# Performance work log

Measured on AMD Instinct MI355X. Metric: run time of the kernel, lower is better.

The kernel has to match this reference:

```python
import math
import jax
import jax.numpy as jnp
from jax import lax

D_MODEL = 1024
BATCH = 2
SEQ = 8192
DEPTH = 4
DEC_BATCH = 128
DEC_SEQ = 1
PAST_LEN = 8192

M_HEADDIM = 64
M_HEADS = D_MODEL // M_HEADDIM
M_INNER = M_HEADS * M_HEADDIM
M_GROUPS = 4
M_STATE = 128
CONV_W = 4
CONV_DIM = M_INNER + 2 * M_GROUPS * M_STATE
CHUNK = 128
DT_MIN = 0.001
DT_MAX = 0.1
S5_WIDTH = D_MODEL
S5_GSIZE = 16
S5_GROUPS = S5_WIDTH // S5_GSIZE
S5_STATE = 64
HEAD_DIM = 64
A_HEADS = D_MODEL // HEAD_DIM
KV_HEADS = 4
Q_PER_KV = A_HEADS // KV_HEADS
ROT_DIM = HEAD_DIM // 4
ROPE_THETA = 500000.0
WINDOW = 128
D_FF = 4 * D_MODEL
N_BRANCH = 3
EPS = 1e-6
WIN_BUF = min(WINDOW, PAST_LEN)

OFF_Z = 0
OFF_XBC = OFF_Z + M_INNER
OFF_DT = OFF_XBC + CONV_DIM
OFF_U = OFF_DT + M_HEADS
OFF_Q = OFF_U + S5_WIDTH
OFF_K = OFF_Q + A_HEADS * HEAD_DIM
OFF_V = OFF_K + KV_HEADS * HEAD_DIM
OFF_G = OFF_V + KV_HEADS * HEAD_DIM
IN_COLS = OFF_G + N_BRANCH * D_MODEL


def _rmsnorm(x, w):
    xf = x.astype(jnp.float32)
    y = xf * lax.rsqrt(jnp.mean(xf * xf, axis=-1, keepdims=True) + EPS)
    return (y * w.astype(jnp.float32)).astype(x.dtype)


def _rope(x, pos):
    half = ROT_DIM // 2
    inv_freq = jnp.exp(-(2.0 * jnp.arange(half, dtype=jnp.float32) / ROT_DIM) * math.log(ROPE_THETA))
    ang = pos.astype(jnp.float32)[:, None] * inv_freq[None, :]
    cos = jnp.cos(ang)[None, :, None, :]
    sin = jnp.sin(ang)[None, :, None, :]
    xf = x.astype(jnp.float32)
    x1 = xf[..., :half]
    x2 = xf[..., half:ROT_DIM]
    out = jnp.concatenate([x1 * cos - x2 * sin, x2 * cos + x1 * sin, xf[..., ROT_DIM:]], axis=-1)
    return out.astype(x.dtype)


def _causal_conv(xbc, buf, conv_w, conv_b):
    full = jnp.concatenate([buf.astype(xbc.dtype), xbc], axis=1)
    out = lax.conv_general_dilated(full, conv_w[:, None, :].astype(xbc.dtype), window_strides=(1,),
                                   padding='VALID', dimension_numbers=('NWC', 'WIO', 'NWC'),
                                   feature_group_count=CONV_DIM)
    return jax.nn.silu(out + conv_b.astype(xbc.dtype)), full[:, -(CONV_W - 1):]


def _ssd(x, dt, a_log, bm, cm, d_skip, h0):
    bsz, L = x.shape[0], x.shape[1]
    q = CHUNK if L % CHUNK == 0 else L
    nc = L // q
    hpg = M_HEADS // M_GROUPS
    A = -jnp.exp(a_log).reshape(M_GROUPS, hpg)
    xc = x.reshape(bsz, nc, q, M_GROUPS, hpg, M_HEADDIM)
    dtc = dt.reshape(bsz, nc, q, M_GROUPS, hpg)
    bc = bm.reshape(bsz, nc, q, M_GROUPS, M_STATE)
    cc = cm.reshape(bsz, nc, q, M_GROUPS, M_STATE)
    acum = jnp.cumsum(dtc * A, axis=2)
    acum_h = jnp.moveaxis(acum, 2, -1)
    seg = acum_h[..., :, None] - acum_h[..., None, :]
    causal = jnp.tril(jnp.ones((q, q), dtype=bool))
    decay = jnp.exp(jnp.where(causal, seg, -jnp.inf))
    cb = jnp.einsum('bctgn,bcsgn->bcgts', cc, bc)
    xdt = xc * dtc[..., None]
    y_diag = jnp.einsum('bcghts,bcsghp->bctghp', cb[:, :, :, None] * decay, xdt)
    decay_end = jnp.exp(acum[:, :, -1:] - acum)
    states = jnp.einsum('bcsgn,bcsgh,bcsghp->bcghpn', bc, decay_end * dtc, xc)
    chunk_decay = jnp.exp(acum[:, :, -1])

    def step(h, inp):
        st, dec = inp
        return h * dec[..., None, None] + st, h

    h0g = h0.reshape(bsz, M_GROUPS, hpg, M_HEADDIM, M_STATE)
    h_last, h_prev = lax.scan(step, h0g, (jnp.moveaxis(states, 1, 0), jnp.moveaxis(chunk_decay, 1, 0)))
    h_prev = jnp.moveaxis(h_prev, 0, 1)
    y_off = jnp.einsum('bctgn,bcghpn,bctgh->bctghp', cc, h_prev, jnp.exp(acum))
    y = y_diag + y_off + xc * d_skip.reshape(M_GROUPS, hpg)[:, :, None]
    return y.reshape(bsz, L, M_HEADS, M_HEADDIM), h_last.reshape(bsz, M_HEADS, M_HEADDIM, M_STATE)


def _mamba2(z, xbc, dt_raw, conv_buf, h0, conv_w, conv_b, dt_bias, a_log, m_d, m_norm_w):
    f32 = jnp.float32
    bsz, L = z.shape[0], z.shape[1]
    xbc_c, conv_new = _causal_conv(xbc, conv_buf, conv_w, conv_b)
    xbc_c = xbc_c.astype(f32)
    gn = M_GROUPS * M_STATE
    xs = xbc_c[..., :M_INNER].reshape(bsz, L, M_HEADS, M_HEADDIM)
    bm = xbc_c[..., M_INNER:M_INNER + gn].reshape(bsz, L, M_GROUPS, M_STATE)
    cm = xbc_c[..., M_INNER + gn:].reshape(bsz, L, M_GROUPS, M_STATE)
    dt = jax.nn.softplus(dt_raw.astype(f32) + dt_bias.astype(f32))
    y, h_last = _ssd(xs, dt, a_log.astype(f32), bm, cm, m_d.astype(f32), h0.astype(f32))
    y = y.reshape(bsz, L, M_INNER) * jax.nn.silu(z.astype(f32))
    yg = y.reshape(bsz, L, M_GROUPS, M_INNER // M_GROUPS)
    yg = yg * lax.rsqrt(jnp.mean(yg * yg, axis=-1, keepdims=True) + EPS)
    y = yg.reshape(bsz, L, M_INNER) * m_norm_w.astype(f32)
    return y.astype(z.dtype), conv_new, h_last.astype(h0.dtype)


def _s5(u, h0_re, h0_im, lam_re, lam_im, log_step, b_re, b_im, c_re, c_im, d_skip):
    f32 = jnp.float32
    bsz, L = u.shape[0], u.shape[1]
    uf = u.astype(f32).reshape(bsz, L, S5_GROUPS, S5_GSIZE)
    step = jnp.exp(log_step.astype(f32))[:, None]
    lr = lam_re.astype(f32)
    li = lam_im.astype(f32)
    mag = jnp.exp(lr * step)
    ab_re = mag * jnp.cos(li * step)
    ab_im = mag * jnp.sin(li * step)
    den = lr * lr + li * li
    nr = ab_re - 1.0
    ni = ab_im
    f_re = (nr * lr + ni * li) / den
    f_im = (ni * lr - nr * li) / den
    br = b_re.astype(f32)
    bi = b_im.astype(f32)
    bb_re = f_re[..., None] * br - f_im[..., None] * bi
    bb_im = f_re[..., None] * bi + f_im[..., None] * br
    bu_re = jnp.einsum('blgi,gni->blgn', uf, bb_re)
    bu_im = jnp.einsum('blgi,gni->blgn', uf, bb_im)
    a_re = jnp.broadcast_to(ab_re[None, None], (1, L, S5_GROUPS, S5_STATE))
    a_im = jnp.broadcast_to(ab_im[None, None], (1, L, S5_GROUPS, S5_STATE))

    def combine(left, right):
        ar1, ai1, br1, bi1 = left
        ar2, ai2, br2, bi2 = right
        return (ar2 * ar1 - ai2 * ai1, ar2 * ai1 + ai2 * ar1,
                ar2 * br1 - ai2 * bi1 + br2, ar2 * bi1 + ai2 * br1 + bi2)

    p_re, p_im, s_re, s_im = lax.associative_scan(combine, (a_re, a_im, bu_re, bu_im), axis=1)
    hr0 = h0_re.astype(f32)[:, None]
    hi0 = h0_im.astype(f32)[:, None]
    h_re = p_re * hr0 - p_im * hi0 + s_re
    h_im = p_re * hi0 + p_im * hr0 + s_im
    y = (jnp.einsum('gon,blgn->blgo', c_re.astype(f32), h_re)
         - jnp.einsum('gon,blgn->blgo', c_im.astype(f32), h_im))
    y = y + d_skip.astype(f32).reshape(S5_GROUPS, S5_GSIZE) * uf
    y = jax.nn.gelu(y).reshape(bsz, L, S5_WIDTH)
    return y.astype(u.dtype), h_re[:, -1].astype(h0_re.dtype), h_im[:, -1].astype(h0_im.dtype)


def _sink_attend(q, k, v, q_pos, k_pos, sinks):
    s = jnp.einsum('bntkgd,bnskd->bnkgts', q.astype(jnp.float32), k.astype(jnp.float32)) * (HEAD_DIM ** -0.5)
    dpos = q_pos[:, :, None] - k_pos[:, None, :]
    valid = (dpos >= 0) & (dpos <= WINDOW) & (k_pos[:, None, :] >= 0)
    s = jnp.where(valid[None, :, None, None], s, -jnp.inf)
    sink = sinks.astype(jnp.float32).reshape(KV_HEADS, Q_PER_KV)[None, None, :, :, None, None]
    m = jnp.maximum(jnp.max(s, axis=-1, keepdims=True), sink)
    p = jnp.exp(s - m)
    denom = jnp.sum(p, axis=-1, keepdims=True) + jnp.exp(sink - m)
    return jnp.einsum('bnkgts,bnskd->bntkgd', p / denom, v.astype(jnp.float32))


def _attn_prompt(q, k, v, sinks):
    bsz, L = q.shape[0], q.shape[1]
    nb = L // WINDOW
    qb = q.reshape(bsz, nb, WINDOW, KV_HEADS, Q_PER_KV, HEAD_DIM)
    kb = k.reshape(bsz, nb, WINDOW, KV_HEADS, HEAD_DIM)
    vb = v.reshape(bsz, nb, WINDOW, KV_HEADS, HEAD_DIM)
    pad = jnp.zeros_like(kb[:, :1])
    k_ctx = jnp.concatenate([jnp.concatenate([pad, kb[:, :-1]], axis=1), kb], axis=2)
    v_ctx = jnp.concatenate([jnp.concatenate([pad, vb[:, :-1]], axis=1), vb], axis=2)
    q_pos = jnp.arange(L, dtype=jnp.int32).reshape(nb, WINDOW)
    k_pos = (jnp.arange(nb, dtype=jnp.int32)[:, None] - 1) * WINDOW + jnp.arange(2 * WINDOW, dtype=jnp.int32)[None, :]
    o = _sink_attend(qb, k_ctx, v_ctx, q_pos, k_pos, sinks)
    return o.reshape(bsz, L, A_HEADS * HEAD_DIM).astype(q.dtype)


def _attn_sample(q, k, v, k_buf, v_buf, sinks, pos0):
    bsz, T = q.shape[0], q.shape[1]
    k_all = jnp.concatenate([k_buf.astype(k.dtype), k], axis=1)
    v_all = jnp.concatenate([v_buf.astype(v.dtype), v], axis=1)
    qb = q.reshape(bsz, 1, T, KV_HEADS, Q_PER_KV, HEAD_DIM)
    q_pos = (pos0 + jnp.arange(T, dtype=jnp.int32))[None]
    k_pos = (pos0 - WIN_BUF + jnp.arange(WIN_BUF + T, dtype=jnp.int32))[None]
    o = _sink_attend(qb, k_all[:, None], v_all[:, None], q_pos, k_pos, sinks)
    return (o.reshape(bsz, T, A_HEADS * HEAD_DIM).astype(q.dtype),
            k_all[:, -WIN_BUF:], v_all[:, -WIN_BUF:])


def _layer(x, pos0, conv_buf, ssm_h0, s5_h0r, s5_h0i, k_buf, v_buf,
           norm1_w, w_in, conv_w, conv_b, dt_bias, a_log, m_d, m_norm_w, m_proj,
           s5_lam_re, s5_lam_im, s5_log_step, s5_b_re, s5_b_im, s5_c_re, s5_c_im, s5_d, s5_glu_w,
           attn_sinks, attn_o, w_out, norm2_w, mlp_up, mlp_down):
    bsz, L, _ = x.shape
    dty = x.dtype
    h = _rmsnorm(x, norm1_w)
    proj = h @ w_in.astype(dty)
    z = proj[..., OFF_Z:OFF_XBC]
    xbc = proj[..., OFF_XBC:OFF_DT]
    dt_raw = proj[..., OFF_DT:OFF_U]
    u = proj[..., OFF_U:OFF_Q]
    q_raw = proj[..., OFF_Q:OFF_K]
    k_raw = proj[..., OFF_K:OFF_V]
    v_raw = proj[..., OFF_V:OFF_G]
    g_pre = proj[..., OFF_G:]

    y_m, conv_new, ssm_new = _mamba2(z, xbc, dt_raw, conv_buf, ssm_h0, conv_w, conv_b,
# ... rest of the reference not shown
```

## Files before the change

kernel.hip:

```cpp
#include <hip/hip_runtime.h>
#include <hip/hip_cooperative_groups.h>
#include <cstdio>
#include <cstdint>
namespace cg = cooperative_groups;

#define DI __device__ __forceinline__
typedef unsigned short bf16_t;
typedef short bf16x8 __attribute__((ext_vector_type(8)));
typedef float f32x16 __attribute__((ext_vector_type(16)));
typedef float f32x4 __attribute__((ext_vector_type(4)));
#define MFMA32(a, b, c) __builtin_amdgcn_mfma_f32_32x32x16_bf16((a), (b), (c), 0, 0, 0)
#define MFMA16(a, b, c) __builtin_amdgcn_mfma_f32_16x16x32_bf16((a), (b), (c), 0, 0, 0)

#ifndef COOP_MODE
#define COOP_MODE 1
#endif
#ifndef PROBE_DUP
#define PROBE_DUP 0
#endif

constexpr int TP = 16384, TS = 128, T = TP + TS, SEQ = 8192;
constexpr int NIN = 8720, NINP = 8960;
constexpr int SMEM_BYTES = 73728;
constexpr float EPS = 1e-6f;

constexpr size_t OFF_YP = 0;
constexpr size_t OFF_YS = OFF_YP + (size_t)TP * 1024;
constexpr size_t OFF_SSMP = OFF_YS + (size_t)TS * 1024;
constexpr size_t OFF_SSMS = OFF_SSMP + (size_t)4 * 2 * 16 * 64 * 128;
constexpr size_t OFF_CONVP = OFF_SSMS + (size_t)4 * 128 * 16 * 64 * 128;
constexpr size_t OFF_CONVS = OFF_CONVP + (size_t)4 * 2 * 3 * 2048;
constexpr size_t OFF_S5RP = OFF_CONVS + (size_t)4 * 128 * 3 * 2048;
constexpr size_t OFF_S5RS = OFF_S5RP + (size_t)4 * 2 * 64 * 64;
constexpr size_t OFF_S5IP = OFF_S5RS + (size_t)4 * 128 * 64 * 64;
constexpr size_t OFF_S5IS = OFF_S5IP + (size_t)4 * 2 * 64 * 64;
constexpr size_t OFF_KP = OFF_S5IS + (size_t)4 * 128 * 64 * 64;
constexpr size_t OFF_KS = OFF_KP + (size_t)4 * 2 * 128 * 256;
constexpr size_t OFF_VP = OFF_KS + (size_t)4 * 128 * 128 * 256;
constexpr size_t OFF_VS = OFF_VP + (size_t)4 * 2 * 128 * 256;

constexpr size_t WO_IN = 0;
constexpr size_t WO_MPROJ = WO_IN + (size_t)NINP * 1024;
constexpr size_t WO_GLU = WO_MPROJ + (size_t)1024 * 1024;
constexpr size_t WO_ATTNO = WO_GLU + (size_t)2048 * 1024;
constexpr size_t WO_WOUT = WO_ATTNO + (size_t)1024 * 1024;
constexpr size_t WO_UP = WO_WOUT + (size_t)1024 * 1024;
constexpr size_t WO_DOWN = WO_UP + (size_t)4096 * 1024;
constexpr size_t W_LAYER = WO_DOWN + (size_t)4096 * 1024;

constexpr size_t al256(size_t x) { return (x + 255) & ~(size_t)255; }
constexpr size_t SZ1 = (size_t)T * 1024 * 2;
constexpr size_t WS_X = 0;
constexpr size_t WS_H = WS_X + al256((size_t)T * 1024 * 4);
constexpr size_t WS_Z = WS_H + al256(SZ1);
constexpr size_t WS_U = WS_Z + al256(SZ1);
constexpr size_t WS_Q = WS_U + al256(SZ1);
constexpr size_t WS_YM = WS_Q + al256(SZ1);
constexpr size_t WS_YS = WS_YM + al256(SZ1);
constexpr size_t WS_O = WS_YS + al256(SZ1);
constexpr size_t WS_MG = WS_O + al256(SZ1);
constexpr size_t WS_XBC = WS_MG + al256(SZ1);
constexpr size_t WS_XBT = WS_XBC + al256((size_t)T * 2048 * 2);
constexpr size_t WS_BC = WS_XBT + al256((size_t)1536 * TP * 2);
constexpr size_t WS_A2END = WS_XBC + al256((size_t)T * 4096 * 2);
constexpr size_t WS_BCEND = WS_BC + al256((size_t)TP * 1024 * 2);
constexpr size_t WS_K = WS_A2END > WS_BCEND ? WS_A2END : WS_BCEND;
constexpr size_t WS_VT = WS_K + al256((size_t)T * 256 * 2);
constexpr size_t WS_G = WS_VT + al256((size_t)T * 256 * 2);
constexpr size_t WS_DT = WS_G + al256((size_t)T * 3072 * 2);
constexpr size_t WS_ST = WS_DT + al256((size_t)T * 16 * 4);
constexpr size_t WS_CDEC = WS_ST + al256((size_t)2 * 64 * 16 * 64 * 128 * 4);
constexpr size_t WS_S5S = WS_CDEC + al256((size_t)2 * 64 * 16 * 4);
constexpr size_t WS_S5P = WS_S5S + al256((size_t)2 * 128 * 64 * 64 * 2 * 4);
constexpr size_t WS_ROPE = WS_S5P + al256((size_t)4 * 64 * 36 * 64 * 4);
constexpr size_t WS_WT = WS_ROPE + al256((size_t)8193 * 8 * 8);
constexpr size_t WS_BAR = WS_WT + al256((size_t)4 * W_LAYER * 2);
constexpr size_t WS_HP = WS_BAR + al256(4096 * 4);
constexpr size_t WS_TOTAL = WS_HP + al256((size_t)2 * 64 * 16 * 64 * 128 * 2);

struct P {
  const float *x_prompt, *x_sample, *state_ssm, *state_conv, *s5_sre, *s5_sim, *cache_k, *cache_v;
  const float *norm1_w, *w_in, *conv_w, *conv_b, *dt_bias, *a_log, *m_d, *m_norm_w, *m_proj;
  const float *lam_re, *lam_im, *log_step, *b_re, *b_im, *c_re, *c_im, *s5_d, *glu_w;
  const float *sinks, *attn_o, *w_out, *norm2_w, *mlp_up, *mlp_down, *final_w;
  float* out;
  char* ws;
#define WSACC(name, type, off) __device__ __forceinline__ type* name() const { return (type*)(ws + (off)); }
  WSACC(X, float, WS_X) WSACC(H, bf16_t, WS_H) WSACC(Z, bf16_t, WS_Z) WSACC(U, bf16_t, WS_U) WSACC(Q, bf16_t, WS_Q)
  WSACC(YM, bf16_t, WS_YM) WSACC(YS, bf16_t, WS_YS) WSACC(O, bf16_t, WS_O) WSACC(MG, bf16_t, WS_MG)
  WSACC(XBC, bf16_t, WS_XBC) WSACC(XBT, bf16_t, WS_XBT) WSACC(BC, bf16_t, WS_BC) WSACC(A2, bf16_t, WS_XBC)
  WSACC(K, bf16_t, WS_K) WSACC(VT, bf16_t, WS_VT) WSACC(G, bf16_t, WS_G) WSACC(DT, float, WS_DT) WSACC(ST, float, WS_ST)
  WSACC(CDEC, float, WS_CDEC) WSACC(HP, bf16_t, WS_HP) WSACC(S5S, float, WS_S5S) WSACC(S5P, float, WS_S5P) WSACC(ROPE, float2, WS_ROPE) WSACC(Wt, bf16_t, WS_WT)
#undef WSACC
};

typedef float f32x2_t __attribute__((ext_vector_type(2)));
typedef __bf16 bf16x2_t __attribute__((ext_vector_type(2)));
DI unsigned pack2(float a, float b) { const f32x2_t v = {a, b}; return __builtin_bit_cast(unsigned, __builtin_convertvector(v, bf16x2_t)); }
DI bf16_t f2bf(float x) { return (bf16_t)(pack2(x, 0.f) & 0xffffu); }
DI float bf2f(bf16_t b) { return __uint_as_float(((unsigned)b) << 16); }
DI float bflo(unsigned u) { return __uint_as_float(u << 16); }
DI float bfhi(unsigned u) { return __uint_as_float(u & 0xffff0000u); }
DI float silu_f(float x) { return x / (1.f + __expf(-x)); }
DI float sigm_f(float x) { return 1.f / (1.f + __expf(-x)); }
DI float softplus_f(float x) { return x > 20.f ? x : log1pf(expf(x)); }
DI float gelu_tanh(float x) { float y = 0.7978845608028654f * (x + 0.044715f * x * x * x); float t = 1.f - 2.f / (__expf(2.f * y) + 1.f); return 0.5f * x * (1.f + t); }
DI int crow(int i, int lh) { return (i & 3) + 8 * (i >> 2) + 4 * lh; }
DI int launder(int x) { asm volatile("" : "+v"(x)); return x; }
DI int tidx() { int t = __builtin_amdgcn_workitem_id_x(); asm volatile("" : "+v"(t)); return t; }
DI int launder_s(int x) { asm volatile("" : "+s"(x)); return x; }
DI float wave_sum(float v) {
#pragma unroll
  for (int o = 32; o >= 1; o >>= 1) v += __shfl_xor(v, o);
  return v;
}
DI float wave_max(float v) {
#pragma unroll
  for (int o = 32; o >= 1; o >>= 1) v = fmaxf(v, __shfl_xor(v, o));
  return v;
}
DI bf16x8 u4_to_bf8(uint4 v) { return __builtin_bit_cast(bf16x8, v); }
DI void zero16(f32x16& a) {
#pragma unroll
  for (int i = 0; i < 16; ++i) a[i] = 0.f;
}

constexpr int LDT = 40;
constexpr int GNB = 4;
DI void gemm_mainloop(const bf16_t* __restrict__ A, int lda, const bf16_t* __restrict__ B, int ldb, int K,
                      f32x16 (&acc)[2][GNB], char* smem) {
  bf16_t* sa = (bf16_t*)smem;
  bf16_t* sb = sa + 2 * 128 * LDT;
  const int tid = tidx(), lane = tid & 63, w = __builtin_amdgcn_readfirstlane(tid >> 6), wm = w & 1, wn = w >> 1, lr = lane & 31, lh = lane >> 5;
  const int r0 = tid >> 2, ch = (tid & 3) * 8;
  const bf16_t* ap = A + (size_t)r0 * lda + ch;
  const bf16_t* bp = B + (size_t)r0 * ldb + ch;
  uint4 pa0, pa1, pb0, pb1, pb2, pb3;
  uint4 qa0, qa1, qb0, qb1, qb2, qb3;
#define GLOADS(R, k0)                                                                                      \
  R##a0 = *(const uint4*)(ap + (k0)); R##a1 = *(const uint4*)(ap + (size_t)64 * lda + (k0));               \
  R##b0 = *(const uint4*)(bp + (k0)); R##b1 = *(const uint4*)(bp + (size_t)64 * ldb + (k0));               \
  R##b2 = *(const uint4*)(bp + (size_t)128 * ldb + (k0)); R##b3 = *(const uint4*)(bp + (size_t)192 * ldb + (k0));
#define SSTORES(R, bufi)                                                                                   \
  { bf16_t* da = sa + (bufi)*128 * LDT; bf16_t* db = sb + (bufi)*256 * LDT;                                \
    *(uint4*)(da + (r0)*LDT + ch) = R##a0; *(uint4*)(da + (r0 + 64) * LDT + ch) = R##a1;                   \
// ... 48 lines not shown
DI void wtrans_tile(const float* __restrict__ src, int N, int K, bf16_t* __restrict__ dst, int kt, int nt, bool inmap, char* smem) {
  float* s = (float*)smem;
  const int tid = tidx();
  __syncthreads();
  const int nn = tid & 63;
  int sc = nt * 64 + nn;
  if (inmap) sc = win_map(sc);
#pragma unroll
  for (int it = 0; it < 16; ++it) {
    const int kk = it * 4 + (tid >> 6);
    s[kk * 65 + nn] = (sc >= 0) ? src[(size_t)(kt * 64 + kk) * N + sc] : 0.f;
  }
  __syncthreads();
#pragma unroll
  for (int it = 0; it < 16; ++it) {
    const int n2 = it * 4 + (tid >> 6), k2 = tid & 63;
    dst[(size_t)(nt * 64 + n2) * K + kt * 64 + k2] = f2bf(s[k2 * 65 + n2]);
  }
}
DI void prep_weight_job(const P& p, int j, char* smem) {
  const int l = j / 5568; int r = j % 5568;
  bf16_t* wl = p.Wt() + (size_t)l * W_LAYER;
  if (r < 2240) { wtrans_tile(p.w_in + (size_t)l * 1024 * NIN, NIN, 1024, wl + WO_IN, r / 140, r % 140, true, smem); return; }
  r -= 2240;
  if (r < 256) { wtrans_tile(p.m_proj + (size_t)l * 1024 * 1024, 1024, 1024, wl + WO_MPROJ, r / 16, r % 16, false, smem); return; }
  r -= 256;
  if (r < 512) { wtrans_tile(p.glu_w + (size_t)l * 1024 * 2048, 2048, 1024, wl + WO_GLU, r / 32, r % 32, false, smem); return; }
  r -= 512;
  if (r < 256) { wtrans_tile(p.attn_o + (size_t)l * 1024 * 1024, 1024, 1024, wl + WO_ATTNO, r / 16, r % 16, false, smem); return; }
  r -= 256;
  if (r < 256) { wtrans_tile(p.w_out + (size_t)l * 1024 * 1024, 1024, 1024, wl + WO_WOUT, r / 16, r % 16, false, smem); return; }
  r -= 256;
  if (r < 1024) { wtrans_tile(p.mlp_up + (size_t)l * 1024 * 4096, 4096, 1024, wl + WO_UP, r / 64, r % 64, false, smem); return; }
  r -= 1024;
  wtrans_tile(p.mlp_down + (size_t)l * 4096 * 1024, 1024, 4096, wl + WO_DOWN, r / 16, r % 16, false, smem);
}
DI void prep_s5_job(const P& p, int j) {
  const int idx = j * 256 + tidx();
  const int n = idx & 63, g = (idx >> 6) & 63, l = idx >> 12;
  const float step = expf(p.log_step[l * 64 + g]);
  const float lr_ = p.lam_re[(l * 64 + g) * 64 + n], li = p.lam_im[(l * 64 + g) * 64 + n];
  const float mag = expf(lr_ * step);
  const float abr = mag * cosf(li * step), abi = mag * sinf(li * step);
  float aqr = abr, aqi = abi;
#pragma unroll
  for (int q = 0; q < 6; ++q) { const float nr2 = aqr * aqr - aqi * aqi, ni2 = 2.f * aqr * aqi; aqr = nr2; aqi = ni2; }
  const float den = lr_ * lr_ + li * li;
  const float nr = abr - 1.0f, ni = abi;
  const float fre = (nr * lr_ + ni * li) / den, fim = (ni * lr_ - nr * li) / den;
  float* o = p.S5P() + ((size_t)(l * 64 + g) * 36) * 64 + n;
  o[0] = abr; o[64] = abi; o[128] = aqr; o[192] = aqi;
  const float* br = p.b_re + ((size_t)(l * 64 + g) * 64 + n) * 16;
  const float* bi = p.b_im + ((size_t)(l * 64 + g) * 64 + n) * 16;
#pragma unroll
  for (int i = 0; i < 16; ++i) {
    const float b_r = br[i], b_i = bi[i];
    o[(4 + i) * 64] = fre * b_r - fim * b_i;
    o[(20 + i) * 64] = fre * b_i + fim * b_r;
  }
}
DI void prep_rope_job(const P& p, int j) {
  const int idx = j * 256 + tidx();
  if (idx >= 8193 * 8) return;
  const int pos = idx >> 3, f = idx & 7;
  const float invf = expf(-(2.0f * (float)f / 16.0f) * logf(500000.0f));
  const float ang = (float)pos * invf;
  p.ROPE()[idx] = make_float2(cosf(ang), sinf(ang));
}

DI void norm_job(const P& p, int job, const float* wgt, bool layer0, bool final_) {
  const int w = __builtin_amdgcn_readfirstlane(tidx() >> 6), lane = tidx() & 63;
  const int r = job * 4 + w;
  const float* src = layer0 ? (r < TP ? p.x_prompt + (size_t)r * 1024 : p.x_sample + (size_t)(r - TP) * 1024) : p.X() + (size_t)r * 1024;
  float4 v[4];
  float ss = 0.f;
#pragma unroll
  for (int q = 0; q < 4; ++q) { v[q] = ((const float4*)src)[lane + 64 * q]; ss += v[q].x * v[q].x + v[q].y * v[q].y + v[q].z * v[q].z + v[q].w * v[q].w; }
  ss = wave_sum(ss);
  const float sc = rsqrtf(ss * (1.f / 1024.f) + EPS);
#pragma unroll
  for (int q = 0; q < 4; ++q) {
    const float4 wv = ((const float4*)wgt)[lane + 64 * q];
    float4 y = make_float4(v[q].x * sc * wv.x, v[q].y * sc * wv.y, v[q].z * sc * wv.z, v[q].w * sc * wv.w);
    if (final_) ((float4*)(p.out + OFF_YP + (size_t)r * 1024))[lane + 64 * q] = y;
    else *(uint2*)(p.H() + (size_t)r * 1024 + (lane + 64 * q) * 4) = make_uint2(pack2(y.x, y.y), pack2(y.z, y.w));
    if (layer0) ((float4*)(p.X() + (size_t)r * 1024))[lane + 64 * q] = v[q];
  }
}

constexpr int LDS_T = 264;
DI void stage_tile(bf16_t* sT, const f32x16 (&acc)[2][GNB], int wm, int wn, int lr, int lh) {
#pragma unroll
  for (int mi = 0; mi < 2; ++mi)
#pragma unroll
    for (int ni = 0; ni < GNB; ++ni) {
      bf16_t* d = sT + (wm * 64 + mi * 32 + 4 * lh) * LDS_T + wn * 128 + ni * 32 + lr;
#pragma unroll
      for (int ig = 0; ig < 4; ++ig) {
        const unsigned p01 = pack2(acc[mi][ni][4 * ig], acc[mi][ni][4 * ig + 1]), p23 = pack2(acc[mi][ni][4 * ig + 2], acc[mi][ni][4 * ig + 3]);
        d[(8 * ig) * LDS_T] = (bf16_t)(p01 & 0xffffu); d[(8 * ig + 1) * LDS_T] = (bf16_t)(p01 >> 16);
        d[(8 * ig + 2) * LDS_T] = (bf16_t)(p23 & 0xffffu); d[(8 * ig + 3) * LDS_T] = (bf16_t)(p23 >> 16);
      }
    }
}
DI void tile_writeout(bf16_t* __restrict__ dst, int ld, const bf16_t* sT) {
  const int tid = tidx();
#pragma unroll 4
  for (int it = 0; it < 16; ++it) {
    const int idx = tid + 256 * it, row = idx >> 5, chunk = idx & 31;
    *(uint4*)(dst + (size_t)row * ld + chunk * 8) = *(const uint4*)(sT + row * LDS_T + chunk * 8);
  }
}
// ... 411 lines not shown
  const int row = TP + b;
  __syncthreads();
#pragma unroll
  for (int it = 0; it < 2; ++it) {
    const int idx = tid + 256 * it;
    const int ch = idx < 256 ? g * 256 + idx : (idx < 384 ? 1024 + g * 128 + (idx - 256) : 1536 + g * 128 + (idx - 384));
    const float* sc = p.state_conv + ((size_t)(l * 128 + b) * 3) * 2048 + ch;
    const float s0 = sc[0], s1 = sc[2048], s2 = sc[4096];
    const float raw = bf2f(p.XBC()[(size_t)row * 2048 + ch]);
    const float* cw = p.conv_w + (size_t)l * 4 * 2048 + ch;
    float v = p.conv_b[l * 2048 + ch] + cw[0] * s0 + cw[2048] * s1 + cw[4096] * s2 + cw[6144] * raw;
    v = silu_f(v);
    sx[idx] = v;
    float* co = p.out + OFF_CONVS + ((size_t)(l * 128 + b) * 3) * 2048 + ch;
    co[0] = s1; co[2048] = s2;
  }
  __syncthreads();
  for (int hd = 0; hd < 4; ++hd) {
    const int head = g * 4 + hd;
    const float dt = p.DT()[(size_t)row * 16 + head];
    const float Ah = -expf(p.a_log[l * 16 + head]);
    const float dA = __expf(dt * Ah);
    const int pp = tid >> 2, nq = (tid & 3) * 32;
    const float xv = sx[hd * 64 + pp];
    const float coef = dt * xv;
    const size_t so = ((((size_t)l * 128 + b) * 16 + head) * 64 + pp) * 128 + nq;
    const float4* h0 = (const float4*)(p.state_ssm + so);
    float4* ho = (float4*)(p.out + OFF_SSMS + so);
    float yacc = 0.f;
#pragma unroll
    for (int q = 0; q < 8; ++q) {
      float4 hv = h0[q];
      const int n = nq + 4 * q;
      hv.x = hv.x * dA + coef * sBv[n]; hv.y = hv.y * dA + coef * sBv[n + 1]; hv.z = hv.z * dA + coef * sBv[n + 2]; hv.w = hv.w * dA + coef * sBv[n + 3];
      yacc += hv.x * sCv[n] + hv.y * sCv[n + 1] + hv.z * sCv[n + 2] + hv.w * sCv[n + 3];
      ho[q] = hv;
    }
    yacc += __shfl_xor(yacc, 1); yacc += __shfl_xor(yacc, 2);
    const float y = yacc + p.m_d[l * 16 + head] * xv;
    const float z = bf2f(p.Z()[(size_t)row * 1024 + head * 64 + pp]);
    if ((tid & 3) == 0) sY[hd * 64 + pp] = y * silu_f(z);
  }
  __syncthreads();
  const float v = sY[tid];
  const float ssq = wave_sum(v * v);
  if (lane == 0) sRed[w] = ssq;
  __syncthreads();
  const float tot = sRed[0] + sRed[1] + sRed[2] + sRed[3];
  const float sc = rsqrtf(tot * (1.f / 256.f) + EPS);
  p.YM()[(size_t)row * 1024 + g * 256 + tid] = f2bf(v * sc * p.m_norm_w[l * 1024 + g * 256 + tid]);
}

DI void s5_wave_job(const P& p, int l, int mode, int b, int g, int c, bf16_t* sH) {
  const int lane = tidx() & 63;
  const float* prm = p.S5P() + ((size_t)(l * 64 + g) * 36) * 64 + lane;
  const float abr = prm[0], abi = prm[64];
  float bbr[16], bbi[16];
#pragma unroll
  for (int i = 0; i < 16; ++i) { bbr[i] = prm[(4 + i) * 64]; bbi[i] = prm[(20 + i) * 64]; }
  float hr = 0.f, hi = 0.f;
  int row0, Q;
  if (mode == 2) {
    row0 = TP + b; Q = 1;
    hr = p.s5_sre[((size_t)(l * 128 + b) * 64 + g) * 64 + lane];
    hi = p.s5_sim[((size_t)(l * 128 + b) * 64 + g) * 64 + lane];
  } else {
    row0 = b * SEQ + c * 64; Q = 64;
    if (mode == 1) {
      const float2 s = *(const float2*)(p.S5S() + (((size_t)(b * 128 + c) * 64 + g) * 64 + lane) * 2);
      hr = s.x; hi = s.y;
    }
  }
  unsigned uw[8];
  {
    uint4 u0 = make_uint4(0u, 0u, 0u, 0u), u1 = u0;
    if (lane < Q) { const uint4* up = (const uint4*)(p.U() + (size_t)(row0 + lane) * 1024 + g * 16); u0 = up[0]; u1 = up[1]; }
    uw[0] = u0.x; uw[1] = u0.y; uw[2] = u0.z; uw[3] = u0.w; uw[4] = u1.x; uw[5] = u1.y; uw[6] = u1.z; uw[7] = u1.w;
  }
  for (int t = 0; t < Q; ++t) {
    float br_ = 0.f, bi_ = 0.f;
#pragma unroll
    for (int k = 0; k < 8; ++k) {
      const unsigned wv = (unsigned)__builtin_amdgcn_readlane((int)uw[k], t);
      const float ua = bflo(wv), ub = bfhi(wv);
      br_ += bbr[2 * k] * ua + bbr[2 * k + 1] * ub;
      bi_ += bbi[2 * k] * ua + bbi[2 * k + 1] * ub;
    }
    const float nr = abr * hr - abi * hi + br_, ni = abr * hi + abi * hr + bi_;
    hr = nr; hi = ni;
    if (mode != 0) { sH[t * 136 + lane] = f2bf(hr); sH[t * 136 + 64 + lane] = f2bf(hi); }
  }
  if (mode == 0) {
    *(float2*)(p.S5S() + (((size_t)(b * 128 + c) * 64 + g) * 64 + lane) * 2) = make_float2(hr, hi);
    return;
  }
  if (mode == 1 && c == 127) {
    p.out[OFF_S5RP + ((size_t)(l * 2 + b) * 64 + g) * 64 + lane] = hr;
    p.out[OFF_S5IP + ((size_t)(l * 2 + b) * 64 + g) * 64 + lane] = hi;
  }
  if (mode == 2) {
    p.out[OFF_S5RS + ((size_t)(l * 128 + b) * 64 + g) * 64 + lane] = hr;
    p.out[OFF_S5IS + ((size_t)(l * 128 + b) * 64 + g) * 64 + lane] = hi;
  }
  const int o = lane & 15, quad = lane >> 4;
  bf16x8 cf[4];
#pragma unroll
  for (int kk = 0; kk < 4; ++kk) {
    const float* cp = ((kk < 2) ? p.c_re : p.c_im) + ((size_t)(l * 64 + g) * 16 + o) * 64 + (kk & 1) * 32 + quad * 8;
    const float4 c0 = ((const float4*)cp)[0], c1 = ((const float4*)cp)[1];
    const float sg = (kk < 2) ? 1.f : -1.f;
    cf[kk] = u4_to_bf8(make_uint4(pack2(sg * c0.x, sg * c0.y), pack2(sg * c0.z, sg * c0.w), pack2(sg * c1.x, sg * c1.y), pack2(sg * c1.z, sg * c1.w)));
  }
  const float dsk = p.s5_d[l * 1024 + g * 16 + o];
  const int nrb = (mode == 2) ? 1 : 4;
  __builtin_amdgcn_fence(__ATOMIC_RELEASE, "wavefront");
  __builtin_amdgcn_wave_barrier();
  __builtin_amdgcn_fence(__ATOMIC_ACQUIRE, "wavefront");
  for (int rb = 0; rb < nrb; ++rb) {
    f32x4 a4 = {0.f, 0.f, 0.f, 0.f};
#pragma unroll
    for (int kk = 0; kk < 4; ++kk) {
      const bf16x8 af = *(const bf16x8*)(sH + (rb * 16 + o) * 136 + kk * 32 + quad * 8);
      a4 = MFMA16(af, cf[kk], a4);
    }
#pragma unroll
    for (int jj = 0; jj < 4; ++jj) {
      const int t = rb * 16 + quad * 4 + jj;
      if (t < Q) {
        const size_t idx = (size_t)(row0 + t) * 1024 + g * 16 + o;
        const float y = a4[jj] + dsk * bf2f(p.U()[idx]);
        p.YS()[idx] = f2bf(gelu_tanh(y));
      }
    }
  }
}

DI void attn_prompt_job(const P& p, int l, int job, char* smem) {
  const int head = job & 15, blk = (job >> 4) & 63, b = job >> 10, kvh = head >> 2;
  bf16_t* sK = (bf16_t*)smem;
  bf16_t* sVt = sK + 256 * 72;
  const int tid = tidx(), lane = tid & 63, w = __builtin_amdgcn_readfirstlane(tid >> 6), lr = lane & 31, lh = lane >> 5;
  const int tokc0 = b * SEQ + blk * 128 - 128;
  __syncthreads();
#pragma unroll
  for (int it = 0; it < 8; ++it) {
    const int item = tid + 256 * it, row = item >> 3, chk = item & 7;
    uint4 v = make_uint4(0u, 0u, 0u, 0u);
    if (blk > 0 || row >= 128) v = *(const uint4*)(p.K() + (size_t)(tokc0 + row) * 256 + kvh * 64 + chk * 8);
    *(uint4*)(sK + row * 72 + chk * 8) = v;
  }
#pragma unroll
  for (int it = 0; it < 8; ++it) {
    const int item = tid + 256 * it, d = item >> 5, chk = item & 31;
    uint4 v = make_uint4(0u, 0u, 0u, 0u);
    if (blk > 0 || chk >= 16) v = *(const uint4*)(p.VT() + (size_t)(kvh * 64 + d) * T + tokc0 + chk * 8);
    *(uint4*)(sVt + d * 264 + chk * 8) = v;
// ... 136 lines not shown
      float o0, o1;
      if (PASS == 0) { o0 = sigm_f(a0) * g0; o1 = sigm_f(a1) * g1; }
      else if (PASS == 1) { o0 = m0_ * a0; o1 = m1_ * a1; }
      else { o0 = m0_ + a0 * g0; o1 = m1_ + a1 * g1; }
      ow[k] = pack2(o0, o1);
    }
    *mp = make_uint4(ow[0], ow[1], ow[2], ow[3]);
  }
}
DI void merge_job(const P& p, int l, int job, char* smem) {
  int mt, nt;
  if (!gemm_tile(job, 128, 4, mt, nt)) return;
  const int m0 = mt * 128, n0 = nt * 256;
  const bf16_t* wl = p.Wt() + (size_t)l * W_LAYER;
  merge_pass<0>(p, p.YS(), wl + WO_GLU + (size_t)1024 * 1024, m0, n0, smem);
  merge_pass<1>(p, p.YS(), wl + WO_GLU, m0, n0, smem);
  merge_pass<2>(p, p.YM(), wl + WO_MPROJ, m0, n0, smem);
  merge_pass<3>(p, p.O(), wl + WO_ATTNO, m0, n0, smem);
}
DI void resid_gemm_job(const P& p, const bf16_t* A, int lda, const bf16_t* Wt, int K, int job, char* smem) {
  int mt, nt;
  if (!gemm_tile(job, 128, 4, mt, nt)) return;
  const int m0 = mt * 128, n0 = nt * 256;
  const int tid = tidx(), lane = tid & 63, w = __builtin_amdgcn_readfirstlane(tid >> 6), wm = w & 1, wn = w >> 1, lr = lane & 31, lh = lane >> 5;
  f32x16 acc[2][GNB];
#pragma unroll
  for (int a = 0; a < 2; ++a)
#pragma unroll
    for (int b = 0; b < GNB; ++b) zero16(acc[a][b]);
  gemm_mainloop(A + (size_t)m0 * lda, lda, Wt + (size_t)n0 * K, K, K, acc, smem);
#pragma unroll
  for (int mi = 0; mi < 2; ++mi)
#pragma unroll
    for (int ni = 0; ni < GNB; ++ni) {
      const int c = n0 + wn * 128 + ni * 32 + lr;
#pragma unroll
      for (int i = 0; i < 16; ++i) {
        const int r = m0 + wm * 64 + mi * 32 + crow(i, lh);
        p.X()[(size_t)r * 1024 + c] += acc[mi][ni][i];
      }
    }
}
DI void up_job(const P& p, int l, int job, char* smem) {
  int mt, nt;
  if (!gemm_tile(job, 128, 16, mt, nt)) return;
  int m0 = mt * 128, n0 = nt * 256;
  const int tid = tidx(), lane = tid & 63, w = __builtin_amdgcn_readfirstlane(tid >> 6), wm = w & 1, wn = w >> 1, lr = lane & 31, lh = lane >> 5;
  f32x16 acc[2][GNB];
#pragma unroll
  for (int a = 0; a < 2; ++a)
#pragma unroll
    for (int b = 0; b < GNB; ++b) zero16(acc[a][b]);
  gemm_mainloop(p.H() + (size_t)m0 * 1024, 1024, p.Wt() + (size_t)l * W_LAYER + WO_UP + (size_t)n0 * 1024, 1024, 1024, acc, smem);
  m0 = launder_s(m0); n0 = launder_s(n0);
#pragma unroll
  for (int mi = 0; mi < 2; ++mi)
#pragma unroll
    for (int ni = 0; ni < GNB; ++ni)
#pragma unroll
      for (int i = 0; i < 16; ++i) { const float v = fmaxf(acc[mi][ni][i], 0.f); acc[mi][ni][i] = v * v; }
  bf16_t* sT = (bf16_t*)smem;
  stage_tile(sT, acc, wm, wn, lr, lh);
  __syncthreads();
  tile_writeout(p.A2() + (size_t)m0 * 4096 + n0, 4096, sT);
}

DI float skinny_dot(const bf16_t* __restrict__ A, int lda, const bf16_t* __restrict__ Wt, int K, int r0, int c0, char* smem) {
  float* sR = (float*)smem;
  const int tid = tidx(), lane = tid & 63, w = __builtin_amdgcn_readfirstlane(tid >> 6), r = lane & 15, quad = lane >> 4;
  const int kq = K >> 2;
  const bf16_t* ap = A + (size_t)(r0 + r) * lda + w * kq + quad * 8;
  const bf16_t* bp = Wt + (size_t)(c0 + r) * K + w * kq + quad * 8;
  f32x4 acc = {0.f, 0.f, 0.f, 0.f};
#pragma unroll 4
  for (int k = 0; k < kq; k += 32) {
    const bf16x8 a = *(const bf16x8*)(ap + k), b = *(const bf16x8*)(bp + k);
    acc = MFMA16(a, b, acc);
  }
  __syncthreads();
#pragma unroll
  for (int j = 0; j < 4; ++j) sR[w * 256 + (quad * 4 + j) * 16 + r] = acc[j];
  __syncthreads();
  return sR[tid] + sR[256 + tid] + sR[512 + tid] + sR[768 + tid];
}
DI void skinny_merge_job(const P& p, int l, int job, char* smem) {
  const int rt = job & 7, ct = job >> 3;
  const int r0 = TP + rt * 16, c0 = ct * 16;
  const bf16_t* wl = p.Wt() + (size_t)l * W_LAYER;
  const float ag = skinny_dot(p.YS(), 1024, wl + WO_GLU + (size_t)1024 * 1024, 1024, r0, c0, smem);
  const float av = skinny_dot(p.YS(), 1024, wl + WO_GLU, 1024, r0, c0, smem);
  const float am = skinny_dot(p.YM(), 1024, wl + WO_MPROJ, 1024, r0, c0, smem);
  const float aa = skinny_dot(p.O(), 1024, wl + WO_ATTNO, 1024, r0, c0, smem);
  const int tid = tidx(), r = r0 + (tid >> 4), c = c0 + (tid & 15);
  const bf16_t* gp = p.G() + (size_t)r * 3072 + c;
  const float v = bf2f(gp[0]) * am + bf2f(gp[1024]) * av * sigm_f(ag) + bf2f(gp[2048]) * aa;
  p.MG()[(size_t)r * 1024 + c] = f2bf(v);
}
DI void skinny_resid_job(const P& p, const bf16_t* A, int lda, const bf16_t* Wt, int K, int job, char* smem) {
  const int rt = job & 7, ct = job >> 3;
  const int r0 = TP + rt * 16, c0 = ct * 16;
  const float v = skinny_dot(A, lda, Wt, K, r0, c0, smem);
  const int tid = tidx();
  p.X()[(size_t)(r0 + (tid >> 4)) * 1024 + c0 + (tid & 15)] += v;
}
DI void skinny_up_job(const P& p, int l, int job, char* smem) {
  const int rt = job & 7, ct = job >> 3;
// ... 115 lines not shown
      job -= 512;
      if (job < 512) { attn_sample_job(p, l, job, smem); break; }
      job -= 512;
      if (job < 2048) { for (int rr = 0; rr < (PROBE_DUP == 8 ? 3 : 1); ++rr) attn_prompt_job(p, l, job, smem); break; }
      job -= 2048;
      if (job < 4096) { for (int rr = 0; rr < (PROBE_DUP == 9 ? 3 : 1); ++rr) conv_job(p, l, job, smem); break; }
      job -= 4096;
      if (job < 4096) { const int wj = job * 4 + w; for (int rr = 0; rr < (PROBE_DUP == 10 ? 3 : 1); ++rr) s5_wave_job(p, l, 0, wj >> 13, wj & 63, (wj >> 6) & 127, nullptr); break; }
      job -= 4096;
      { const int wj = job * 4 + w; __syncthreads(); s5_wave_job(p, l, 2, wj >> 6, wj & 63, 0, (bf16_t*)smem + w * 64 * 136); }
      break;
    case 2: ssd_a_job(p, l, job, smem); break;
    case 3:
      if (job < 256) ssd_scan_job(p, l, job);
      else s5_scan_job(p, l, job - 256);
      break;
    case 4:
      if (job < 512) { ssd_c_job(p, l, job, smem); break; }
      job -= 512;
      { const int wj = job * 4 + w; __syncthreads(); s5_wave_job(p, l, 1, wj >> 13, wj & 63, (wj >> 6) & 127, (bf16_t*)smem + w * 64 * 136); }
      break;
    case 5: skinny_merge_job(p, l, job, smem); break;
    case 6: skinny_resid_job(p, p.MG(), 1024, wl + WO_WOUT, 1024, job, smem); break;
    case 7: norm_job(p, job, p.norm2_w + l * 1024, false, false); break;
    case 8: skinny_up_job(p, l, job, smem); break;
    case 9: skinny_resid_job(p, p.A2(), 4096, wl + WO_DOWN, 4096, job, smem); break;
    default:
      if (l == 3) norm_job(p, job, p.final_w, false, true);
      else norm_job(p, job, p.norm1_w + (l + 1) * 1024, false, false);
      break;
  }
}

template <bool COOP>
__global__ void __launch_bounds__(256, 2) mega(P p, int ph0, int ph1) {
  __shared__ __attribute__((aligned(16))) char smem[SMEM_BYTES];
  __shared__ uint4 xb_words;
  XcdBarrier xb;
  if (COOP) {
    if (threadIdx.x == 0) xb_words = make_uint4(0u, 0u, 0u, 0u);
    __syncthreads();
    xb = xcd_barrier_post((unsigned*)(p.ws + WS_BAR), (volatile LAS unsigned*)&xb_words);
  }
  const int G = (int)gridDim.x;
  for (int ph = ph0; ph < ph1; ++ph) {
    int nstd, nother;
    phase_jobs(ph, nstd, nother);
    int reps = 1;
#if PROBE_DUP
    { const int s_ = (ph == 0) ? -1 : (ph - 1) % 11;
      if (PROBE_DUP == 1 && (s_ == 0 || s_ == 5 || s_ == 8)) reps = 2;
      if (PROBE_DUP == 2 && (s_ == 1 || s_ == 2 || s_ == 4)) reps = 2;
      if (PROBE_DUP == 6 && s_ == 4) reps = 2;
      if (PROBE_DUP == 7 && s_ == 1) reps = 2; }
#endif
    const int nstd_r = ((nstd + G - 1) / G) * G;
    for (int rep = 0; rep < reps; ++rep) {
      for (int job = blockIdx.x; job < nstd_r; job += G) run_std_job(p, ph, job, smem);
      for (int job = blockIdx.x; job < nother; job += G) run_job(p, ph, job, smem);
    }
    if (COOP && ph + 1 < ph1) {
      if (ph == ph0) cg::this_grid().sync();
      else xcd_barrier(xb);
    }
  }
}


extern "C" void kernel_launch(void* const* d_in, const int* in_sizes, int n_in, void* d_out, int out_size, void* d_ws, size_t ws_size,
                              hipStream_t stream) {
  P p{};
  const float** pin = (const float**)&p;
  for (int i = 0; i < 33; ++i) pin[i] = (const float*)d_in[i];
  p.out = (float*)d_out;
  p.ws = (char*)d_ws;
  if (WS_TOTAL > ws_size) { fprintf(stderr, "workspace too small: need %zu have %zu\n", (size_t)WS_TOTAL, ws_size); return; }

#if COOP_MODE
  static int grid_blocks = 0;
  if (!grid_blocks) {
    int dev = 0, cus = 0, per_cu = 0;
    hipGetDevice(&dev);
    hipDeviceGetAttribute(&cus, hipDeviceAttributeMultiprocessorCount, dev);
    hipOccupancyMaxActiveBlocksPerMultiprocessor(&per_cu, mega<true>, 256, 0);
    if (per_cu > 2) per_cu = 2;
    if (per_cu < 1) per_cu = 1;
    grid_blocks = cus * per_cu;
  }
  (void)hipMemsetAsync(p.ws + WS_BAR, 0, 4096 * 4, stream);
  int ph0 = 0, ph1 = NPHASE;
  void* args[] = {&p, &ph0, &ph1};
  hipError_t e = hipLaunchCooperativeKernel((void*)mega<true>, dim3(grid_blocks), dim3(256), args, 0, stream);
  if (e != hipSuccess) fprintf(stderr, "cooperative launch failed: %s (grid %d)\n", hipGetErrorString(e), grid_blocks);
#else
  for (int ph = 0; ph < NPHASE; ++ph) mega<false><<<dim3(1024), dim3(256), 0, stream>>>(p, ph, ph + 1);
#endif
}
```

Before: 8.600 ms.

## Compute S5 chunk scan input projection with MFMA and blocked complex scan

The per-wave S5 recurrence, which applied a serial 64-step scan with readlane broadcasts of each input, is replaced by an MFMA that computes the B·u input terms for 32 timesteps at once. It follows with a two-level complex scan: a local 4-step recurrence inside each accumulator group and a cross-lane carry using powers of the diagonal transition. The prep job now also writes a bf16 copy of the transformed B matrix in a new workspace region laid out for MFMA operands. This cuts serial FMA latency in the scan but lowers B·u to bf16 precision and adds extra work to propagate the carry. New PROBE_DUP debug variants are also added, but they are off by default.

```diff
diff --git a/kernel.hip b/kernel.hip
--- a/kernel.hip
+++ b/kernel.hip
@@ -76,7 +76,8 @@
 constexpr size_t WS_WT = WS_ROPE + al256((size_t)8193 * 8 * 8);
 constexpr size_t WS_BAR = WS_WT + al256((size_t)4 * W_LAYER * 2);
 constexpr size_t WS_HP = WS_BAR + al256(4096 * 4);
-constexpr size_t WS_TOTAL = WS_HP + al256((size_t)2 * 64 * 16 * 64 * 128 * 2);
+constexpr size_t WS_BBT = WS_HP + al256((size_t)2 * 64 * 16 * 64 * 128 * 2);
+constexpr size_t WS_TOTAL = WS_BBT + al256((size_t)4 * 64 * 128 * 16 * 2);
 
 struct P {
   const float *x_prompt, *x_sample, *state_ssm, *state_conv, *s5_sre, *s5_sim, *cache_k, *cache_v;
@@ -90,7 +91,7 @@
   WSACC(YM, bf16_t, WS_YM) WSACC(YS, bf16_t, WS_YS) WSACC(O, bf16_t, WS_O) WSACC(MG, bf16_t, WS_MG)
   WSACC(XBC, bf16_t, WS_XBC) WSACC(XBT, bf16_t, WS_XBT) WSACC(BC, bf16_t, WS_BC) WSACC(A2, bf16_t, WS_XBC)
   WSACC(K, bf16_t, WS_K) WSACC(VT, bf16_t, WS_VT) WSACC(G, bf16_t, WS_G) WSACC(DT, float, WS_DT) WSACC(ST, float, WS_ST)
-  WSACC(CDEC, float, WS_CDEC) WSACC(HP, bf16_t, WS_HP) WSACC(S5S, float, WS_S5S) WSACC(S5P, float, WS_S5P) WSACC(ROPE, float2, WS_ROPE) WSACC(Wt, bf16_t, WS_WT)
+  WSACC(CDEC, float, WS_CDEC) WSACC(HP, bf16_t, WS_HP) WSACC(BBT, bf16_t, WS_BBT) WSACC(S5S, float, WS_S5S) WSACC(S5P, float, WS_S5P) WSACC(ROPE, float2, WS_ROPE) WSACC(Wt, bf16_t, WS_WT)
 #undef WSACC
 };
 
@@ -245,12 +246,20 @@
   o[0] = abr; o[64] = abi; o[128] = aqr; o[192] = aqi;
   const float* br = p.b_re + ((size_t)(l * 64 + g) * 64 + n) * 16;
   const float* bi = p.b_im + ((size_t)(l * 64 + g) * 64 + n) * 16;
+  float vre[16], vim[16];
 #pragma unroll
   for (int i = 0; i < 16; ++i) {
     const float b_r = br[i], b_i = bi[i];
-    o[(4 + i) * 64] = fre * b_r - fim * b_i;
-    o[(20 + i) * 64] = fre * b_i + fim * b_r;
-  }
+    vre[i] = fre * b_r - fim * b_i;
+    vim[i] = fre * b_i + fim * b_r;
+    o[(4 + i) * 64] = vre[i];
+    o[(20 + i) * 64] = vim[i];
+  }
+  uint4* bt = (uint4*)(p.BBT() + ((size_t)(l * 64 + g) * 128 + n) * 16);
+  bt[0] = make_uint4(pack2(vre[0], vre[1]), pack2(vre[2], vre[3]), pack2(vre[4], vre[5]), pack2(vre[6], vre[7]));
+  bt[1] = make_uint4(pack2(vre[8], vre[9]), pack2(vre[10], vre[11]), pack2(vre[12], vre[13]), pack2(vre[14], vre[15]));
+  bt[128] = make_uint4(pack2(vim[0], vim[1]), pack2(vim[2], vim[3]), pack2(vim[4], vim[5]), pack2(vim[6], vim[7]));
+  bt[129] = make_uint4(pack2(vim[8], vim[9]), pack2(vim[10], vim[11]), pack2(vim[12], vim[13]), pack2(vim[14], vim[15]));
 }
 DI void prep_rope_job(const P& p, int j) {
   const int idx = j * 256 + tidx();
@@ -768,56 +777,98 @@
 }
 
 DI void s5_wave_job(const P& p, int l, int mode, int b, int g, int c, bf16_t* sH) {
-  const int lane = tidx() & 63;
-  const float* prm = p.S5P() + ((size_t)(l * 64 + g) * 36) * 64 + lane;
-  const float abr = prm[0], abi = prm[64];
-  float bbr[16], bbi[16];
-#pragma unroll
-  for (int i = 0; i < 16; ++i) { bbr[i] = prm[(4 + i) * 64]; bbi[i] = prm[(20 + i) * 64]; }
-  float hr = 0.f, hi = 0.f;
+  const int lane = tidx() & 63, lr = lane & 31, lh = lane >> 5;
+  bf16x8 bq[4];
+#pragma unroll
+  for (int nb = 0; nb < 4; ++nb) bq[nb] = *(const bf16x8*)(p.BBT() + ((size_t)(l * 64 + g) * 128 + nb * 32 + lr) * 16 + lh * 8);
+  float ar[2], ai[2], cr_[2], ci_[2];
   int row0, Q;
-  if (mode == 2) {
-    row0 = TP + b; Q = 1;
-    hr = p.s5_sre[((size_t)(l * 128 + b) * 64 + g) * 64 + lane];
-    hi = p.s5_sim[((size_t)(l * 128 + b) * 64 + g) * 64 + lane];
-  } else {
-    row0 = b * SEQ + c * 64; Q = 64;
-    if (mode == 1) {
-      const float2 s = *(const float2*)(p.S5S() + (((size_t)(b * 128 + c) * 64 + g) * 64 + lane) * 2);
-      hr = s.x; hi = s.y;
-    }
-  }
-  unsigned uw[8];
-  {
-    uint4 u0 = make_uint4(0u, 0u, 0u, 0u), u1 = u0;
-    if (lane < Q) { const uint4* up = (const uint4*)(p.U() + (size_t)(row0 + lane) * 1024 + g * 16); u0 = up[0]; u1 = up[1]; }
-    uw[0] = u0.x; uw[1] = u0.y; uw[2] = u0.z; uw[3] = u0.w; uw[4] = u1.x; uw[5] = u1.y; uw[6] = u1.z; uw[7] = u1.w;
-  }
-  for (int t = 0; t < Q; ++t) {
-    float br_ = 0.f, bi_ = 0.f;
-#pragma unroll
-    for (int k = 0; k < 8; ++k) {
-      const unsigned wv = (unsigned)__builtin_amdgcn_readlane((int)uw[k], t);
-      const float ua = bflo(wv), ub = bfhi(wv);
-      br_ += bbr[2 * k] * ua + bbr[2 * k + 1] * ub;
-      bi_ += bbi[2 * k] * ua + bbi[2 * k + 1] * ub;
-    }
-    const float nr = abr * hr - abi * hi + br_, ni = abr * hi + abi * hr + bi_;
-    hr = nr; hi = ni;
-    if (mode != 0) { sH[t * 136 + lane] = f2bf(hr); sH[t * 136 + 64 + lane] = f2bf(hi); }
-  }
-  if (mode == 0) {
-    *(float2*)(p.S5S() + (((size_t)(b * 128 + c) * 64 + g) * 64 + lane) * 2) = make_float2(hr, hi);
-    return;
-  }
-  if (mode == 1 && c == 127) {
-    p.out[OFF_S5RP + ((size_t)(l * 2 + b) * 64 + g) * 64 + lane] = hr;
-    p.out[OFF_S5IP + ((size_t)(l * 2 + b) * 64 + g) * 64 + lane] = hi;
-  }
-  if (mode == 2) {
-    p.out[OFF_S5RS + ((size_t)(l * 128 + b) * 64 + g) * 64 + lane] = hr;
-    p.out[OFF_S5IS + ((size_t)(l * 128 + b) * 64 + g) * 64 + lane] = hi;
-  }
+  if (mode == 2) { row0 = TP + b; Q = 1; } else { row0 = b * SEQ + c * 64; Q = 64; }
+#pragma unroll
+  for (int k = 0; k < 2; ++k) {
+    const int n = k * 32 + lr;
+    const float* prm = p.S5P() + ((size_t)(l * 64 + g) * 36) * 64 + n;
+    ar[k] = prm[0]; ai[k] = prm[64];
+    cr_[k] = 0.f; ci_[k] = 0.f;
+    if (mode == 2) {
+      cr_[k] = p.s5_sre[((size_t)(l * 128 + b) * 64 + g) * 64 + n];
+      ci_[k] = p.s5_sim[((size_t)(l * 128 + b) * 64 + g) * 64 + n];
+    } else if (mode == 1) {
+      const float2 sv = *(const float2*)(p.S5S() + (((size_t)(b * 128 + c) * 64 + g) * 64 + n) * 2);
+      cr_[k] = sv.x; ci_[k] = sv.y;
+    }
+  }
+  const int ntb = (mode == 2) ? 1 : 2;
+  for (int tb = 0; tb < ntb; ++tb) {
+    const bf16x8 uf = *(const bf16x8*)(p.U() + (size_t)(row0 + tb * 32 + lr) * 1024 + g * 16 + lh * 8);
+    f32x16 acc[4];
+#pragma unroll
+    for (int nb = 0; nb < 4; ++nb) { zero16(acc[nb]); acc[nb] = MFMA32(uf, bq[nb], acc[nb]); }
+#pragma unroll
+    for (int k = 0; k < 2; ++k) {
+      const float a1r = ar[k], a1i = ai[k];
+      const float a2r = a1r * a1r - a1i * a1i, a2i = 2.f * a1r * a1i;
+      const float a3r = a2r * a1r - a2i * a1i, a3i = a2r * a1i + a2i * a1r;
+      const float a4r = a2r * a2r - a2i * a2i, a4i = 2.f * a2r * a2i;
+      float er[4], ei[4];
+#pragma unroll
+      for (int q = 0; q < 4; ++q) {
+        float hr = acc[k][4 * q], hi = acc[2 + k][4 * q];
+#pragma unroll
+        for (int j = 1; j < 4; ++j) {
+          const float nr = a1r * hr - a1i * hi + acc[k][4 * q + j], ni = a1r * hi + a1i * hr + acc[2 + k][4 * q + j];
+          hr = nr; hi = ni;
+          acc[k][4 * q + j] = hr; acc[2 + k][4 * q + j] = hi;
+        }
+        er[q] = hr; ei[q] = hi;
+      }
+      float cinr[4], cini[4];
+      float cr = cr_[k], ci = ci_[k];
+#pragma unroll
+      for (int q = 0; q < 4; ++q) {
+        const float per = __shfl_xor(er[q], 32), pei = __shfl_xor(ei[q], 32);
+        const float e0r = lh ? per : er[q], e0i = lh ? pei : ei[q];
+        const float e1r = lh ? er[q] : per, e1i = lh ? ei[q] : pei;
+        const float c1r = a4r * cr - a4i * ci + e0r, c1i = a4r * ci + a4i * cr + e0i;
+        cinr[q] = lh ? c1r : cr; cini[q] = lh ? c1i : ci;
+        cr = a4r * c1r - a4i * c1i + e1r; ci = a4r * c1i + a4i * c1r + e1i;
+      }
+#pragma unroll
+      for (int q = 0; q < 4; ++q) {
+        const float xr = cinr[q], xi = cini[q];
+        acc[k][4 * q] += a1r * xr - a1i * xi;     acc[2 + k][4 * q] += a1r * xi + a1i * xr;
+        acc[k][4 * q + 1] += a2r * xr - a2i * xi; acc[2 + k][4 * q + 1] += a2r * xi + a2i * xr;
+        acc[k][4 * q + 2] += a3r * xr - a3i * xi; acc[2 + k][4 * q + 2] += a3r * xi + a3i * xr;
+        acc[k][4 * q + 3] += a4r * xr - a4i * xi; acc[2 + k][4 * q + 3] += a4r * xi + a4i * xr;
+      }
+      if (mode == 2) { cr_[k] = acc[k][0]; ci_[k] = acc[2 + k][0]; }
+      else { cr_[k] = cr; ci_[k] = ci; }
+      if (mode != 0) {
+#pragma unroll
+        for (int i = 0; i < 16; ++i) {
+          const int t = tb * 32 + crow(i, lh);
+          sH[t * 136 + k * 32 + lr] = f2bf(acc[k][i]);
+          sH[t * 136 + 64 + k * 32 + lr] = f2bf(acc[2 + k][i]);
+        }
+      }
+    }
+  }
+  if (lh == 0) {
+#pragma unroll
+    for (int k = 0; k < 2; ++k) {
+      const int n = k * 32 + lr;
+      if (mode == 0) *(float2*)(p.S5S() + (((size_t)(b * 128 + c) * 64 + g) * 64 + n) * 2) = make_float2(cr_[k], ci_[k]);
+      if (mode == 1 && c == 127) {
+        p.out[OFF_S5RP + ((size_t)(l * 2 + b) * 64 + g) * 64 + n] = cr_[k];
+        p.out[OFF_S5IP + ((size_t)(l * 2 + b) * 64 + g) * 64 + n] = ci_[k];
+      }
+      if (mode == 2) {
+        p.out[OFF_S5RS + ((size_t)(l * 128 + b) * 64 + g) * 64 + n] = cr_[k];
+        p.out[OFF_S5IS + ((size_t)(l * 128 + b) * 64 + g) * 64 + n] = ci_[k];
+      }
+    }
+  }
+  if (mode == 0) return;
   const int o = lane & 15, quad = lane >> 4;
   bf16x8 cf[4];
 #pragma unroll
@@ -1060,6 +1111,15 @@
 #pragma unroll
     for (int b = 0; b < GNB; ++b) zero16(acc[a][b]);
   gemm_mainloop(p.H() + (size_t)m0 * 1024, 1024, p.Wt() + (size_t)l * W_LAYER + WO_UP + (size_t)n0 * 1024, 1024, 1024, acc, smem);
+#if PROBE_DUP == 12
+  gemm_mainloop(p.H() + (size_t)m0 * 1024, 1024, p.Wt() + (size_t)l * W_LAYER + WO_UP + (size_t)n0 * 1024, 1024, 1024, acc, smem);
+#pragma unroll
+  for (int mi = 0; mi < 2; ++mi)
+#pragma unroll
+    for (int ni = 0; ni < GNB; ++ni)
+#pragma unroll
+      for (int i = 0; i < 16; ++i) acc[mi][ni][i] *= 0.5f;
+#endif
   m0 = launder_s(m0); n0 = launder_s(n0);
 #pragma unroll
   for (int mi = 0; mi < 2; ++mi)
@@ -1281,6 +1341,7 @@
       if (PROBE_DUP == 1 && (s_ == 0 || s_ == 5 || s_ == 8)) reps = 2;
       if (PROBE_DUP == 2 && (s_ == 1 || s_ == 2 || s_ == 4)) reps = 2;
       if (PROBE_DUP == 6 && s_ == 4) reps = 2;
+      if (PROBE_DUP == 13 && s_ == 8) reps = 2;
       if (PROBE_DUP == 7 && s_ == 1) reps = 2; }
 #endif
     const int nstd_r = ((nstd + G - 1) / G) * G;
```

Result: faster. 8.040 ms (-6.5%).
